# Performance work log

Hardware: AMD Instinct MI355X
Metric: run time of the kernel (lower is better)

Reference implementation:

```python
import math
import jax, jax.numpy as jnp
from jax import lax

D_MODEL = 1024
BATCH = 32
SEQ = 256
DEPTH = 4
DEC_BATCH = 4
DEC_SEQ = 1024

GRID_W = 64
N_MIXERS = 3
N_SSM_LAYERS = (DEPTH + 2) // 3
N_GMLP_LAYERS = (DEPTH + 1) // 3
N_CONV_LAYERS = DEPTH // 3

SSM_WIDTH = D_MODEL
SSM_GROUP = 16
SSM_GROUPS = SSM_WIDTH // SSM_GROUP
SSM_STATE = 64
N_DIR = 2
DT_MIN = 1e-3
DT_MAX = 1e-1

GMLP_WIDTH = 2 * D_MODEL
GMLP_CHUNK = 128
GMLP_GROUP_DIM = 128
GMLP_GROUPS = GMLP_WIDTH // GMLP_GROUP_DIM

CONV_WIDTH = 3
FFN_HIDDEN = 4 * D_MODEL
N_MOD = 6
EPS = 1e-6


def rms_norm(x, g):
    xf = x.astype(jnp.float32)
    y = xf * lax.rsqrt(jnp.mean(xf * xf, axis=-1, keepdims=True) + EPS)
    return (y * g.astype(jnp.float32)).astype(x.dtype)


def layer_norm_plain(x):
    xf = x.astype(jnp.float32)
    mu = jnp.mean(xf, axis=-1, keepdims=True)
    xc = xf - mu
    return (xc * lax.rsqrt(jnp.mean(xc * xc, axis=-1, keepdims=True) + EPS)).astype(x.dtype)


def adaln(cond, w, b):
    m = jax.nn.silu(cond) @ w + b
    return jnp.split(m[:, None, :], N_MOD, axis=-1)


def modulate(h, shift, scale):
    return h * (1.0 + scale) + shift


def grid_pos_embed(n_tokens):
    rows = n_tokens // GRID_W
    t = jnp.arange(rows * GRID_W)
    r = (t // GRID_W).astype(jnp.float32)
    col = (t % GRID_W).astype(jnp.float32)
    quarter = D_MODEL // 4
    freq = 1.0 / (10000.0 ** (jnp.arange(quarter, dtype=jnp.float32) / quarter))
    ar = r[:, None] * freq
    ac = col[:, None] * freq
    return jnp.concatenate([jnp.sin(ar), jnp.cos(ar), jnp.sin(ac), jnp.cos(ac)], axis=-1)


def cmul(ar, ai, br, bi):
    return ar * br - ai * bi, ar * bi + ai * br


def _scan_combine(e1, e2):
    a1r, a1i, b1r, b1i = e1
    a2r, a2i, b2r, b2i = e2
    ar, ai = cmul(a2r, a2i, a1r, a1i)
    br, bi = cmul(a2r, a2i, b1r, b1i)
    return ar, ai, br + b2r, bi + b2i


def zoh(lam_re, lam_im, log_dt, b_re, b_im):
    dt = jnp.exp(log_dt.astype(jnp.float32))[..., None]
    lr = lam_re.astype(jnp.float32)
    li = lam_im.astype(jnp.float32)
    mag = jnp.exp(lr * dt)
    ab_re = mag * jnp.cos(li * dt)
    ab_im = mag * jnp.sin(li * dt)
    den = lr * lr + li * li
    nr, ni = cmul(ab_re - 1.0, ab_im, lr, -li)
    f_re, f_im = nr / den, ni / den
    bb_re, bb_im = cmul(f_re[..., None], f_im[..., None], b_re.astype(jnp.float32), b_im.astype(jnp.float32))
    return ab_re, ab_im, bb_re, bb_im


def ssm_mixer(h, w_in, lam_re, lam_im, log_dt, b_re, b_im, c_re, c_im, d_skip, w_out, h0_re, h0_im):
    bsz, length, _ = h.shape
    u = (h @ w_in).astype(jnp.float32)
    ug = u.reshape(bsz, length, SSM_GROUPS, SSM_GROUP)
    ab_re, ab_im, bb_re, bb_im = zoh(lam_re, lam_im, log_dt, b_re, b_im)
    bu_re = jnp.einsum('blgp,kgnp->kblgn', ug, bb_re)
    bu_im = jnp.einsum('blgp,kgnp->kblgn', ug, bb_im)
    y = d_skip.astype(jnp.float32) * u
    states = []
    for k, rev in ((0, False), (1, True)):
        a_re = jnp.broadcast_to(ab_re[k][None, None], bu_re[k].shape)
        a_im = jnp.broadcast_to(ab_im[k][None, None], bu_im[k].shape)
        acr, aci, sr, si = lax.associative_scan(_scan_combine, (a_re, a_im, bu_re[k], bu_im[k]), reverse=rev, axis=1)
        if h0_re is not None:
            pr, pim = cmul(acr, aci, h0_re[:, k][:, None].astype(jnp.float32), h0_im[:, k][:, None].astype(jnp.float32))
            sr, si = sr + pr, si + pim
        yk = (jnp.einsum('blgn,gpn->blgp', sr, c_re[k].astype(jnp.float32))
              - jnp.einsum('blgn,gpn->blgp', si, c_im[k].astype(jnp.float32)))
        y = y + yk.reshape(bsz, length, SSM_WIDTH)
        states.append((sr, si))
    z = jax.nn.gelu(y.astype(h.dtype))
    a, g = jnp.split(z @ w_out, 2, axis=-1)
    return a * jax.nn.sigmoid(g), states[0], states[1]


def gmlp_mixer(h, w_in, w_s, b_s, w_out):
    bsz, length, _ = h.shape
    z = jax.nn.gelu(h @ w_in)
    u, v = jnp.split(z, 2, axis=-1)
    v = layer_norm_plain(v)
    vc = v.reshape(bsz, length // GMLP_CHUNK, GMLP_CHUNK, GMLP_GROUPS, GMLP_GROUP_DIM)
    s = jnp.einsum('gpq,bcqgd->bcpgd', w_s, vc) + b_s.T[None, None, :, :, None]
    return (u * s.reshape(bsz, length, GMLP_WIDTH)) @ w_out


def conv_mixer(h, w_in, conv_w, w_out):
    gb, gc, xh = jnp.split(h @ w_in, 3, axis=-1)
    y = lax.conv_general_dilated(gc * xh, conv_w[:, None, :], window_strides=(1,),
                                 padding=((CONV_WIDTH // 2, CONV_WIDTH // 2),),
                                 dimension_numbers=('NWC', 'WIO', 'NWC'),
                                 feature_group_count=D_MODEL)
    return (gb * y) @ w_out


def sqrelu_ffn(h, w1, w2):
    return jnp.square(jax.nn.relu(h @ w1)) @ w2


def setup_inputs(seed: int = 0) -> dict:
    key = jax.random.key(seed)
    ks = jax.random.split(key, 32)
    f32 = jnp.float32

    def nrm(k, shape, scale):
        return jax.random.normal(k, shape, f32) * scale

    n_idx = jnp.arange(SSM_STATE, dtype=f32)
    ssm_shape = (N_SSM_LAYERS, N_DIR, SSM_GROUPS, SSM_STATE)
    return {
        "x_prompt": nrm(ks[0], (BATCH, SEQ, D_MODEL), 1.0),
        "x_sample": nrm(ks[1], (DEC_BATCH, DEC_SEQ, D_MODEL), 1.0),
        "state_ssm_re": nrm(ks[2], (DEC_BATCH, N_SSM_LAYERS, N_DIR, SSM_GROUPS, SSM_STATE), 0.05),
        "state_ssm_im": nrm(ks[3], (DEC_BATCH, N_SSM_LAYERS, N_DIR, SSM_GROUPS, SSM_STATE), 0.05),
        "c": nrm(ks[4], (DEC_BATCH, D_MODEL), 1.0),
        "c_ctx": nrm(ks[5], (D_MODEL,), 1.0),
        "w_mod": nrm(ks[6], (DEPTH, D_MODEL, N_MOD * D_MODEL), 0.5 * D_MODEL ** -0.5),
        "b_mod": nrm(ks[7], (DEPTH, N_MOD * D_MODEL), 0.01),
        "g_mix": 1.0 + nrm(ks[8], (DEPTH, D_MODEL), 0.02),
        "g_ffn": 1.0 + nrm(ks[9], (DEPTH, D_MODEL), 0.02),
        "ffn_w1": nrm(ks[10], (DEPTH, D_MODEL, FFN_HIDDEN), D_MODEL ** -0.5),
        "ffn_w2": nrm(ks[11], (DEPTH, FFN_HIDDEN, D_MODEL), FFN_HIDDEN ** -0.5),
        "ssm_w_in": nrm(ks[12], (N_SSM_LAYERS, D_MODEL, SSM_WIDTH), D_MODEL ** -0.5),
        "ssm_lam_re": -0.5 + nrm(ks[13], ssm_shape, 0.01),
        "ssm_lam_im": math.pi * n_idx + nrm(ks[14], ssm_shape, 0.01),
        "ssm_log_dt": jax.random.uniform(ks[15], (N_SSM_LAYERS, N_DIR, SSM_GROUPS), f32,
                                         minval=math.log(DT_MIN), maxval=math.log(DT_MAX)),
        "ssm_b_re": nrm(ks[16], ssm_shape + (SSM_GROUP,), (2.0 * SSM_GROUP) ** -0.5),
        "ssm_b_im": nrm(ks[17], ssm_shape + (SSM_GROUP,), (2.0 * SSM_GROUP) ** -0.5),
        "ssm_c_re": nrm(ks[18], (N_SSM_LAYERS, N_DIR, SSM_GROUPS, SSM_GROUP, SSM_STATE), (2.0 * SSM_STATE) ** -0.5),
        "ssm_c_im": nrm(ks[19], (N_SSM_LAYERS, N_DIR, SSM_GROUPS, SSM_GROUP, SSM_STATE), (2.0 * SSM_STATE) ** -0.5),
        "ssm_d": nrm(ks[20], (N_SSM_LAYERS, SSM_WIDTH), 1.0),
        "ssm_w_out": nrm(ks[21], (N_SSM_LAYERS, SSM_WIDTH, 2 * D_MODEL), SSM_WIDTH ** -0.5),
        "gmlp_w_in": nrm(ks[22], (N_GMLP_LAYERS, D_MODEL, 2 * GMLP_WIDTH), D_MODEL ** -0.5),
        "gmlp_w_s": nrm(ks[23], (N_GMLP_LAYERS, GMLP_GROUPS, GMLP_CHUNK, GMLP_CHUNK), GMLP_CHUNK ** -0.5),
        "gmlp_b_s": 1.0 + nrm(ks[24], (N_GMLP_LAYERS, GMLP_GROUPS, GMLP_CHUNK), 0.02),
        "gmlp_w_out": nrm(ks[25], (N_GMLP_LAYERS, GMLP_WIDTH, D_MODEL), GMLP_WIDTH ** -0.5),
        "conv_w_in": nrm(ks[26], (N_CONV_LAYERS, D_MODEL, 3 * D_MODEL), D_MODEL ** -0.5),
        "conv_w": nrm(ks[27], (N_CONV_LAYERS, CONV_WIDTH, D_MODEL), CONV_WIDTH ** -0.5),
        "conv_w_out": nrm(ks[28], (N_CONV_LAYERS, D_MODEL, D_MODEL), D_MODEL ** -0.5),
        "g_final": 1.0 + nrm(ks[29], (D_MODEL,), 0.02),
    }


def reference(x_prompt, x_sample, state_ssm_re, state_ssm_im, c, c_ctx, w_mod, b_mod, g_mix, g_ffn,
              ffn_w1, ffn_w2, ssm_w_in, ssm_lam_re, ssm_lam_im, ssm_log_dt, ssm_b_re, ssm_b_im,
              ssm_c_re, ssm_c_im, ssm_d, ssm_w_out, gmlp_w_in, gmlp_w_s, gmlp_b_s, gmlp_w_out,
              conv_w_in, conv_w, conv_w_out, g_final):
    xp = x_prompt
    n_lat = x_sample.shape[1]
    xs = x_sample + grid_pos_embed(n_lat).astype(x_sample.dtype)[None]
    cond_p = c_ctx[None, :]
    new_re, new_im = [], []
    for i in range(DEPTH):
        kind, j = i % N_MIXERS, i // N_MIXERS
        mp = adaln(cond_p, w_mod[i], b_mod[i])
        ms = adaln(c, w_mod[i], b_mod[i])
        hp = modulate(rms_norm(xp, g_mix[i]), mp[0], mp[1])
        hs = modulate(rms_norm(xs, g_mix[i]), ms[0], ms[1])
        if kind == 0:
            sp = (ssm_w_in[j], ssm_lam_re[j], ssm_lam_im[j], ssm_log_dt[j], ssm_b_re[j], ssm_b_im[j],
                  ssm_c_re[j], ssm_c_im[j], ssm_d[j], ssm_w_out[j])
            op, (fr, fi), (br, bi) = ssm_mixer(hp, *sp, None, None)
            os_, _, _ = ssm_mixer(hs, *sp, state_ssm_re[:, j], state_ssm_im[:, j])
            new_re.append(jnp.stack([fr[:, -1], br[:, 0]], axis=1))
            new_im.append(jnp.stack([fi[:, -1], bi[:, 0]], axis=1))
        elif kind == 1:
            op = gmlp_mixer(hp, gmlp_w_in[j], gmlp_w_s[j], gmlp_b_s[j], gmlp_w_out[j])
            os_ = gmlp_mixer(hs, gmlp_w_in[j], gmlp_w_s[j], gmlp_b_s[j], gmlp_w_out[j])
        else:
            op = conv_mixer(hp, conv_w_in[j], conv_w[j], conv_w_out[j])
            os_ = conv_mixer(hs, conv_w_in[j], conv_w[j], conv_w_out[j])
        xp = xp + mp[2] * op.astype(xp.dtype)
        xs = xs + ms[2] * os_.astype(xs.dtype)
        xp = xp + mp[5] * sqrelu_ffn(modulate(rms_norm(xp, g_ffn[i]), mp[3], mp[4]), ffn_w1[i], ffn_w2[i])
        xs = xs + ms[5] * sqrelu_ffn(modulate(rms_norm(xs, g_ffn[i]), ms[3], ms[4]), ffn_w1[i], ffn_w2[i])
    y_prompt = rms_norm(xp, g_final)
    y_sample = rms_norm(xs, g_final)
    return (y_prompt, y_sample, jnp.stack(new_re, axis=1), jnp.stack(new_im, axis=1))
```

## Files before the change

### kernel.hip

```cpp
#include <hip/hip_runtime.h>
#include <cstdio>
#include <cstdint>
#include <hip/hip_cooperative_groups.h>
namespace mk {
namespace cg = cooperative_groups;
#define LAS __attribute__((address_space(3)))
#define GAS __attribute__((address_space(1)))
typedef unsigned short bf16_t;
typedef short bf16x8 __attribute__((ext_vector_type(8)));
typedef short s16x4 __attribute__((ext_vector_type(4)));
typedef float f32x4 __attribute__((ext_vector_type(4)));
typedef float f32x2 __attribute__((ext_vector_type(2)));
typedef unsigned u32x4 __attribute__((ext_vector_type(4)));
typedef unsigned u32x2 __attribute__((ext_vector_type(2)));

constexpr int D = 1024, M = 12288, MP = 8192, FF = 4096, NCH = 768;
constexpr float EPS = 1e-6f;
constexpr int BM = 256, BK = 64, HALF = 128, HTB = HALF * BK * 2, STAGE_BYTES = 8 * HTB, NXCD = 8, WGM = 8;

typedef __bf16 bf16x2_t __attribute__((ext_vector_type(2)));
__device__ __forceinline__ unsigned cvt_pk_bf16(float lo, float hi) { const f32x2 v = {lo, hi}; const bf16x2_t b = __builtin_convertvector(v, bf16x2_t); return __builtin_bit_cast(unsigned, b); }
__device__ __forceinline__ unsigned f2bf(float f) { unsigned u = __builtin_bit_cast(unsigned, f); return (u + 0x7fffu + ((u >> 16) & 1u)) >> 16; }
__device__ __forceinline__ float bf_lo(unsigned w) { return __uint_as_float(w << 16); }
__device__ __forceinline__ float bf_hi(unsigned w) { return __uint_as_float(w & 0xffff0000u); }
__device__ __forceinline__ float rcp_f(float x) { return __builtin_amdgcn_rcpf(x); }
__device__ __forceinline__ float rsq_f(float x) { return __builtin_amdgcn_rsqf(x); }
__device__ __forceinline__ float gelu_tanh(float x) {
    const float t = x * x * (0.044715f * -2.0f * 0.7978845608028654f * 1.4426950408889634f) + (-2.0f * 0.7978845608028654f * 1.4426950408889634f);
    return x * rcp_f(1.0f + __builtin_amdgcn_exp2f(x * t));
}
__device__ __forceinline__ float sigmoid_f(float x) { return rcp_f(1.0f + __builtin_amdgcn_exp2f(x * -1.4426950408889634f)); }
__device__ __forceinline__ int lane_id() { int r; asm volatile("v_mbcnt_lo_u32_b32 %0, -1, 0\n\tv_mbcnt_hi_u32_b32 %0, -1, %0" : "=v"(r)); return r; }
__device__ __forceinline__ int cond_of_pm(int pm) { return pm < 32 ? 0 : 1 + ((pm - 32) >> 2); }
__device__ __forceinline__ int cond_of_row(int row) { return row < MP ? 0 : 1 + ((row - MP) >> 10); }

__host__ __device__ __forceinline__ int lds_byte(int r, int c) { const int st = (r >> 4) * 2 + (c >> 5), rr = r & 15, cc = c & 31, ob = rr * 64 + cc * 2; return st * 1024 + (ob ^ (((ob >> 9) & 1) << 5)); }
__host__ __device__ __forceinline__ void stage_rc(int b, int& R, int& C) { const int st = b / 1024, sb = b % 1024, swz = sb ^ (((sb >> 9) & 1) << 5); R = (st >> 1) * 16 + swz / 64; C = (st & 1) * 32 + (swz % 64) / 2; }
__host__ __device__ __forceinline__ int perm32(int rho) { const int n = rho >> 4, i = rho & 15; return 8 * (i >> 2) + 4 * n + (i & 3); }

struct Unit { int pm, pn; };
struct Gemm { const GAS char* A; const GAS char* Bt; int K; int lda; int ldb; size_t kstepA, hstepA, tstepA; int mode; };
struct ARowMajor { static __device__ __forceinline__ unsigned voff(int R, int C, int lda) { return (unsigned)(R * lda + C) * 2u; } };
struct AGroupChunk { static __device__ __forceinline__ unsigned voff(int R, int C, int) { return (unsigned)((((C >> 4) * NCH + (R >> 4)) * 256) + (R & 15) * 16 + (C & 15)) * 2u; } };
__device__ inline Gemm gemm_rowmajor(const GAS void* A, int lda, const GAS void* Bt, int ldb, int K) {
    Gemm g; g.A = (const GAS char*)A; g.Bt = (const GAS char*)Bt; g.K = K; g.lda = lda; g.ldb = ldb; g.kstepA = BK * 2; g.hstepA = (size_t)HALF * lda * 2; g.tstepA = 2 * g.hstepA; g.mode = 0; return g; }
__device__ inline Gemm gemm_groupchunk(const GAS void* A, const GAS void* Bt, int ldb, int K) {
    Gemm g; g.A = (const GAS char*)A; g.Bt = (const GAS char*)Bt; g.K = K; g.lda = 0; g.ldb = ldb; g.kstepA = (size_t)4 * NCH * 256 * 2; g.hstepA = 8 * 256 * 2; g.tstepA = 16 * 256 * 2; g.mode = 0; return g; }
// ... 223 lines not shown
                float sr = 0.f, si = 0.f;
                if (mt == 2) { const unsigned o = ((((unsigned)sl * 2 + j) * 2 + k) * 64 + g) * 64 + n; sr = h0_re[o]; si = h0_im[o]; }
                GAS bf16_t* so = UgS + ((size_t)g * NCH + mt * 256) * 512 + 256 + k * 128 + n;
                for (int i = 0; i < len; ++i) {
                    const int row = k == 0 ? r0 + i : r0 + len - 1 - i;
                    so[(unsigned)row * 512u] = (bf16_t)f2bf(sr); so[(unsigned)row * 512u + 64u] = (bf16_t)f2bf(si);
                    const float ar = T[lidx(row, n)], ai2 = T[lidx(row, 64 + n)];
                    const float nr = lr * sr - li * si + ar, ni = lr * si + li * sr + ai2; sr = nr; si = ni;
                }
                if (mt < 2) { const unsigned o = ((((unsigned)(mt * 16 + sl) * 2 + j) * 2 + k) * 64 + g) * 64 + n; new_re[o] = sr; new_im[o] = si; }
            }
            __syncthreads();
        }
    }
};
struct EpiY {
    static constexpr bool PERM = true, AFTER_DRAIN = false;
    GAS bf16_t* Zg;
    __device__ __forceinline__ void operator()(AccRef acc, const Unit& u, int ui, const LAS unsigned char* lds, int wr, int wc, int fr, int fq) const {
        const int row0 = u.pm * BM + wr * 64 + fr, col0 = wc * 32 + 8 * fq;
#pragma unroll
        for (int ai = 0; ai < 2; ++ai)
#pragma unroll
            for (int m = 0; m < 4; ++m) { GAS bf16_t* rp = Zg + (size_t)(row0 + ai * HALF + m * 16) * 256 + col0;
#pragma unroll
                for (int bj = 0; bj < 2; ++bj) { const f32x4 v0 = acc[ai][bj][m][0], v1 = acc[ai][bj][m][1];
                    u32x4 w; w.x = cvt_pk_bf16(gelu_tanh(v0[0]), gelu_tanh(v0[1])); w.y = cvt_pk_bf16(gelu_tanh(v0[2]), gelu_tanh(v0[3]));
                    w.z = cvt_pk_bf16(gelu_tanh(v1[0]), gelu_tanh(v1[1])); w.w = cvt_pk_bf16(gelu_tanh(v1[2]), gelu_tanh(v1[3]));
                    *(GAS u32x4*)(rp + bj * HALF) = w; } }
    }
};
template <bool GATED> struct EpiRes {
    static constexpr bool PERM = true, AFTER_DRAIN = false;
    GAS float* X; GAS bf16_t* XN; GAS float* rowss_next; bool has_next;
    __device__ __forceinline__ void operator()(AccRef acc, const Unit& u, int ui, const LAS unsigned char* lds, int wr, int wc, int fr, int fq) const {
        constexpr int NB = GATED ? 1 : 2, NBATCH = 2 * NB;
        const int row0 = u.pm * BM + wr * 64 + fr, col0 = u.pn * (GATED ? HALF : BM) + wc * 32 + 8 * fq;
        const LAS float* tg = (const LAS float*)(lds + T_GATE) + ui * 256 + wc * 32 + 8 * fq; const LAS float* tn = (const LAS float*)(lds + T_GSN) + ui * 256 + wc * 32 + 8 * fq;
        f32x4 x0_[2][2], x1_[2][2], x2_[2][2];
#define RES_LOAD(dst, b_) do { const int bj_ = (b_) / 4, ai_ = ((b_) / 2) % 2, mh_ = (b_) % 2; _Pragma("unroll") for (int mm = 0; mm < 2; ++mm) { \
            const GAS float* xp = X + ((unsigned)(row0 + ai_ * HALF + (mh_ * 2 + mm) * 16) * (unsigned)D + (unsigned)(col0 + bj_ * HALF)); dst[mm][0] = *(const GAS f32x4*)xp; dst[mm][1] = *(const GAS f32x4*)(xp + 4); } } while (0)
#define RES_PROC(src, b_) do { const int bj = (b_) / 4, ai = ((b_) / 2) % 2, mh = (b_) % 2; \
            const f32x4 g0 = *(const LAS f32x4*)(tg + bj * HALF), g1 = *(const LAS f32x4*)(tg + bj * HALF + 4), n0 = *(const LAS f32x4*)(tn + bj * HALF), n1 = *(const LAS f32x4*)(tn + bj * HALF + 4); \
            _Pragma("unroll") for (int mm = 0; mm < 2; ++mm) { const int m = mh * 2 + mm; \
                const unsigned r = (unsigned)(row0 + ai * HALF + m * 16), off = r * (unsigned)D + (unsigned)(col0 + bj * HALF); \
                f32x4 v0 = acc[ai][bj][m][0], v1 = acc[ai][bj][m][1]; \
                if (GATED) { const f32x4 q0 = acc[ai][1][m][0], q1 = acc[ai][1][m][1]; \
                    _Pragma("unroll") for (int j = 0; j < 4; ++j) { v0[j] *= sigmoid_f(q0[j]); v1[j] *= sigmoid_f(q1[j]); } } \
                const f32x4 x0 = src[mm][0] + g0 * v0, x1 = src[mm][1] + g1 * v1; \
                *(GAS f32x4*)(X + off) = x0; *(GAS f32x4*)(X + off + 4) = x1; \
                if (has_next) { \
                    float a = (x0[0] * x0[0] + x0[1] * x0[1]) + (x0[2] * x0[2] + x0[3] * x0[3]) + (x1[0] * x1[0] + x1[1] * x1[1]) + (x1[2] * x1[2] + x1[3] * x1[3]); \
                    const f32x4 y0 = x0 * n0, y1 = x1 * n1; \
                    u32x4 w; w.x = cvt_pk_bf16(y0[0], y0[1]); w.y = cvt_pk_bf16(y0[2], y0[3]); w.z = cvt_pk_bf16(y1[0], y1[1]); w.w = cvt_pk_bf16(y1[2], y1[3]); \
                    *(GAS u32x4*)(XN + off) = w; \
                    a += __shfl_xor(a, 16); a += __shfl_xor(a, 32); \
                    if (fq == 0) rowss_next[r * 32u + (unsigned)(GATED ? u.pn * 4 + wc : (u.pn * 2 + bj) * 4 + wc)] = a; } } } while (0)
        constexpr int NBT = 4 * NB;
        RES_LOAD(x0_, 0); RES_LOAD(x1_, 1); RES_LOAD(x2_, 2);
        RES_PROC(x0_, 0); RES_LOAD(x0_, 3);
        RES_PROC(x1_, 1); if (NBT > 4) RES_LOAD(x1_, 4);
        RES_PROC(x2_, 2); if (NBT > 4) RES_LOAD(x2_, 5);
        RES_PROC(x0_, 3);
        if (NBT > 4) { RES_LOAD(x0_, 6); RES_PROC(x1_, 4); RES_LOAD(x1_, 7); RES_PROC(x2_, 5); RES_PROC(x0_, 6); RES_PROC(x1_, 7); }
#undef RES_LOAD
#undef RES_PROC
    }
};

#define XB_TMO      128
#define XB_XCNT(j)  (256  + 64 * (j))
#define XB_XSUB(j)  (1280 + 64 * (j))
#define XB_XGEN(j)  (2304 + 64 * (j))
#define XB_TOP      3328
#define XB_TOPGEN   3392
#define XCD_BAR_WORDS 3456
#define XB_SPIN_CAP (1u << 18)
__device__ __forceinline__ unsigned xb_ld(GAS unsigned* p)              { return __hip_atomic_load(p, __ATOMIC_RELAXED, __HIP_MEMORY_SCOPE_AGENT); }
__device__ __forceinline__ unsigned xb_add(GAS unsigned* p, unsigned v) { return __hip_atomic_fetch_add(p, v, __ATOMIC_RELAXED, __HIP_MEMORY_SCOPE_AGENT); }
__device__ __forceinline__ unsigned xb_xcc_id() { return (unsigned)__builtin_amdgcn_s_getreg((3 << 11) | 20) & 0xFu; }
#define XB_SPIN(cond, bar) do { unsigned _sp = 0; while (cond) { __builtin_amdgcn_s_sleep(1); \
    if ((++_sp & 255u) == 0u) { if (xb_ld(&(bar)[XB_TMO])) break; if (_sp > XB_SPIN_CAP) { (void)xb_add(&(bar)[XB_TMO], 1u); break; } } } } while (0)
struct XcdBarrier { GAS unsigned* bar; unsigned x; volatile LAS unsigned* st; };
__device__ __forceinline__ XcdBarrier xcd_barrier_post(GAS unsigned* bar, volatile LAS unsigned* st) {
    XcdBarrier b; b.bar = bar; b.x = xb_xcc_id(); b.st = st;
    if (threadIdx.x == 0) (void)xb_add(&bar[XB_XCNT(b.x)], 1u);
    return b;
}
__device__ __forceinline__ void xcd_barrier_complete(GAS unsigned* bar, unsigned x, unsigned& nloc, unsigned& nx) {
    const unsigned G = gridDim.x * gridDim.y * gridDim.z;
    unsigned sum, cnt, mine, sp = 0u;
    for (;;) {
        sum = 0u; cnt = 0u;
#pragma unroll 1
        for (unsigned j = 0; j < 16; ++j) { const unsigned c = xb_ld(&bar[XB_XCNT(j)]); sum += c; cnt += (c > 0u) ? 1u : 0u; }
        mine = xb_ld(&bar[XB_XCNT(x)]);
        if (sum == G) break;
// ... 16 lines not shown
        if (old + 1u == (gen + 1u) * nloc) {
            __builtin_amdgcn_fence(__ATOMIC_RELEASE, "agent");
            asm volatile("s_waitcnt vmcnt(0)" ::: "memory");
            const unsigned og = xb_add(&bar[XB_TOP], 1u);
            const unsigned tg = og / nx;
            if (og + 1u == (tg + 1u) * nx) xb_add(&bar[XB_TOPGEN], 1u);
            else XB_SPIN(xb_ld(&bar[XB_TOPGEN]) == tg, bar);
            __builtin_amdgcn_fence(__ATOMIC_ACQUIRE, "agent");
            xb_add(&bar[XB_XGEN(bx_)], 1u);
            asm volatile("s_waitcnt vmcnt(0)" ::: "memory");
        } else {
            XB_SPIN(xb_ld(&bar[XB_XGEN(bx_)]) == gen, bar);
            __builtin_amdgcn_fence(__ATOMIC_ACQUIRE, "agent");
            asm volatile("s_waitcnt vmcnt(0)" ::: "memory");
        }
    }
    __syncthreads();
}

constexpr size_t MiB = 1u << 20;
constexpr size_t WS_CTL = 0, CTL_BYTES = 2 * MiB;
constexpr int CW_BAR = 4096;
constexpr size_t WS_TAB = 2 * MiB;
constexpr size_t TAB_GSA = WS_TAB, TAB_GSB = TAB_GSA + 4 * 5 * 1024 * 4, TAB_SWA = TAB_GSB + 4 * 5 * 1024 * 4, TAB_SWB = TAB_SWA + 4 * 5 * 4096 * 4, TAB_LAMT = TAB_SWB + 4 * 5 * 4096 * 4;
static_assert(TAB_LAMT + 2 * 64 * 2 * 64 * 2 * 4 <= 4 * MiB, "tables");
constexpr size_t WS_W1 = 4 * MiB, WS_W2 = 36 * MiB, WS_SWIN = 68 * MiB, WS_SWOUT = 72 * MiB, WS_GWIN = 80 * MiB, WS_GWOUT = 88 * MiB, WS_GWS = 92 * MiB,
                 WS_CWIN = 93 * MiB, WS_CWOUT = 99 * MiB, WS_BTY = 101 * MiB, WS_BTS = 133 * MiB;
constexpr size_t WS_XN = 149 * MiB;
constexpr size_t WS_R = 173 * MiB;
constexpr size_t WS_R2 = 269 * MiB;
constexpr size_t WS_ROWSS = 317 * MiB;
constexpr size_t WS_VSTAT = 329 * MiB;
constexpr size_t WS_MODS = 335 * MiB;
constexpr size_t WS_END = 336 * MiB;

constexpr int LDS_BYTES = 147456;
constexpr int MISC_OFF = STAGE_BYTES;

struct Args { const float* in[30]; float* out; unsigned char* ws; int ph_lo, ph_hi; int mode, pad; };

__device__ __forceinline__ unsigned pk2(float lo, float hi) { return f2bf(lo) | (f2bf(hi) << 16); }
__device__ __forceinline__ float wave_sum(float v) {
#pragma unroll
    for (int o = 1; o < 64; o <<= 1) v += __shfl_xor(v, o);
    return v;
}
template <int MAP> __device__ __forceinline__ int rowmap(int n) {
    if (MAP == 1) { const int half = n >> 10, c = n & 1023; return (c >> 7) * 256 + half * 128 + (c & 127); }
    return n;
}
template <int MAP> __device__ __forceinline__ void transpose_item(const GAS float* W, int K, int N, GAS bf16_t* WT, LAS float* scr, int item, int lane) {
    const int nblk = N / 32, kb = item / nblk, nb = item % nblk, k0 = 64 * kb, n0 = 32 * nb;
    float wv[32];
#pragma unroll
    for (int i = 0; i < 32; ++i) wv[i] = W[(size_t)(k0 + 2 * i + (lane >> 5)) * N + n0 + (lane & 31)];
#pragma unroll
    for (int i = 0; i < 32; ++i) scr[(2 * i + (lane >> 5)) * 33 + (lane & 31)] = wv[i];
    asm volatile("s_waitcnt lgkmcnt(0)" ::: "memory");
    const int c = lane & 7;
#pragma unroll
    for (int j = 0; j < 4; ++j) { const int n = (lane >> 3) + 8 * j; const LAS float* s = scr + (8 * c) * 33 + n;
        u32x4 o; o.x = pk2(s[0 * 33], s[1 * 33]); o.y = pk2(s[2 * 33], s[3 * 33]); o.z = pk2(s[4 * 33], s[5 * 33]); o.w = pk2(s[6 * 33], s[7 * 33]);
        *(GAS u32x4*)(WT + (size_t)rowmap<MAP>(n0 + n) * K + k0 + 8 * c) = o; }
    asm volatile("s_waitcnt lgkmcnt(0)" ::: "memory");
}

__device__ __forceinline__ void ssm_build(const Args& a, int j, int g, int part, LAS unsigned char* lds, GAS unsigned char* ws, int tid) {
// ... 108 lines not shown
    const int cg = task % 48, l = task / 48, wave = tid >> 6, lane = tid & 63, half = lane >> 5, c4 = lane & 31;
    const GAS float* c = inp(lds, 4); const GAS float* c_ctx = inp(lds, 5); const GAS float* w_mod = inp(lds, 6); const GAS float* b_mod = inp(lds, 7);
    LAS float* sil = (LAS float*)lds;
    LAS float* red = sil + 5 * 1024;
    __syncthreads();
    for (int i = tid; i < 5 * 1024; i += 512) { const int ci = i >> 10, k = i & 1023; const float v = ci == 0 ? c_ctx[k] : c[(ci - 1) * 1024 + k]; sil[i] = v / (1.0f + expf(-v)); }
    __syncthreads();
    const GAS float* w = w_mod + ((size_t)l * 1024 + wave * 128 + half) * 6144 + cg * 128 + c4 * 4;
    f32x4 acc[5];
#pragma unroll
    for (int ci = 0; ci < 5; ++ci) acc[ci] = (f32x4){0.f, 0.f, 0.f, 0.f};
#pragma unroll 1
    for (int b = 0; b < 2; ++b) {
        f32x4 wv[32];
#pragma unroll
        for (int i = 0; i < 32; ++i) wv[i] = *(const GAS f32x4*)(w + (size_t)(b * 64 + 2 * i) * 6144);
#pragma unroll
        for (int i = 0; i < 32; ++i) { const int k = wave * 128 + b * 64 + 2 * i + half;
#pragma unroll
            for (int ci = 0; ci < 5; ++ci) acc[ci] += wv[i] * sil[ci * 1024 + k]; }
    }
#pragma unroll
    for (int ci = 0; ci < 5; ++ci) {
#pragma unroll
        for (int q = 0; q < 4; ++q) acc[ci][q] += __shfl_xor(acc[ci][q], 32);
        if (half == 0) *(LAS f32x4*)(red + (wave * 5 + ci) * 128 + c4 * 4) = acc[ci]; }
    __syncthreads();
    for (int i = tid; i < 5 * 128; i += 512) { const int ci = i >> 7, cc = i & 127; float t = 0.f;
#pragma unroll
        for (int wv2 = 0; wv2 < 8; ++wv2) t += red[(wv2 * 5 + ci) * 128 + cc];
        mods[((size_t)l * 5 + ci) * 6144 + cg * 128 + cc] = t + b_mod[l * 6144 + cg * 128 + cc]; }
}

__device__ __forceinline__ void xinit_row(const LAS unsigned char* lds, GAS float* X, int row, int lane) {
    GAS f32x4* o = (GAS f32x4*)(X + (size_t)row * D) + lane;
    if (row < MP) { const GAS f32x4* s = (const GAS f32x4*)(inp(lds, 0) + (size_t)row * D) + lane;
#pragma unroll
        for (int q = 0; q < 4; ++q) o[64 * q] = s[64 * q];
        return; }
    const GAS f32x4* s = (const GAS f32x4*)(inp(lds, 1) + (size_t)(row - MP) * D) + lane;
    const int t = (row - MP) & 1023; const float rr = (float)(t >> 6), cc = (float)(t & 63);
    float freq[4];
#pragma unroll
    for (int e = 0; e < 4; ++e) freq[e] = expf(-(float)(4 * lane + e) * (9.210340371976184f / 256.0f));
    f32x4 v[4];
#pragma unroll
    for (int q = 0; q < 4; ++q) v[q] = s[64 * q];
#pragma unroll
    for (int e = 0; e < 4; ++e) { float sr, cr, sc, cc2; sincosf(rr * freq[e], &sr, &cr); sincosf(cc * freq[e], &sc, &cc2); v[0][e] += sr; v[1][e] += cr; v[2][e] += sc; v[3][e] += cc2; }
#pragma unroll
    for (int q = 0; q < 4; ++q) o[64 * q] = v[q];
}


__device__ __forceinline__ void sw_job(const GAS float* mods, int l, int sidx, const GAS bf16_t* WT, int N, GAS float* dst, int dld, int wv, int nw, int lane) {
    float sh[5][16];
#pragma unroll
    for (int ci = 0; ci < 5; ++ci) { const GAS float* sp = mods + ((size_t)l * 5 + ci) * 6144 + sidx * 1024 + lane * 16;
#pragma unroll
        for (int q = 0; q < 4; ++q) { const f32x4 v = *(const GAS f32x4*)(sp + 4 * q); sh[ci][4 * q] = v[0]; sh[ci][4 * q + 1] = v[1]; sh[ci][4 * q + 2] = v[2]; sh[ci][4 * q + 3] = v[3]; } }
    for (int r = wv * 8; r < N; r += nw * 8) {
        u32x4 w0[8], w1[8];
#pragma unroll
        for (int nn = 0; nn < 8; ++nn) { w0[nn] = *(const GAS u32x4*)(WT + (size_t)(r + nn) * D + lane * 16); w1[nn] = *(const GAS u32x4*)(WT + (size_t)(r + nn) * D + lane * 16 + 8); }
#pragma unroll
        for (int nn = 0; nn < 8; ++nn) {
            const float wf[16] = {bf_lo(w0[nn].x), bf_hi(w0[nn].x), bf_lo(w0[nn].y), bf_hi(w0[nn].y), bf_lo(w0[nn].z), bf_hi(w0[nn].z), bf_lo(w0[nn].w), bf_hi(w0[nn].w),
                                  bf_lo(w1[nn].x), bf_hi(w1[nn].x), bf_lo(w1[nn].y), bf_hi(w1[nn].y), bf_lo(w1[nn].z), bf_hi(w1[nn].z), bf_lo(w1[nn].w), bf_hi(w1[nn].w)};
#pragma unroll
            for (int ci = 0; ci < 5; ++ci) { float t = 0.f;
#pragma unroll
                for (int q = 0; q < 16; ++q) t += wf[q] * sh[ci][q];
                t = wave_sum(t);
                if (lane == 0) dst[ci * dld + r + nn] = t; }
        }
    }
}
__device__ __forceinline__ void sw_mix_job(GAS unsigned char* ws, const GAS float* mods, int l, int wv, int nw, int lane) {
    GAS float* swA = (GAS float*)(ws + TAB_SWA);
    if (l == 0) sw_job(mods, 0, 0, (const GAS bf16_t*)(ws + WS_SWIN), 1024, swA, 1024, wv, nw, lane);
    else if (l == 1) sw_job(mods, 1, 0, (const GAS bf16_t*)(ws + WS_GWIN), 4096, swA + 1 * 5 * 4096, 4096, wv, nw, lane);
    else if (l == 2) sw_job(mods, 2, 0, (const GAS bf16_t*)(ws + WS_CWIN), 3072, swA + 2 * 5 * 4096, 3072, wv, nw, lane);
    else sw_job(mods, 3, 0, (const GAS bf16_t*)(ws + WS_SWIN) + (size_t)D * D, 1024, swA + 3 * 5 * 4096, 1024, wv, nw, lane);
}
// ... 22 lines not shown
#define GMODE(g) g.mode = args.mode
#else
#define GMODE(g)
#endif
#ifndef MK_ALLCG
#define MK_ALLCG 0
#endif
__global__ void __launch_bounds__(512, 2) fwd(Args args) {
    extern __shared__ __attribute__((aligned(16))) unsigned char lds_raw[];
    LAS unsigned char* lds_k = (LAS unsigned char*)lds_raw;
    volatile LAS unsigned* MISC = (volatile LAS unsigned*)(lds_k + MISC_OFF);
    const int tid = threadIdx.x, lane = tid & 63, wave = __builtin_amdgcn_readfirstlane(tid >> 6);
    const int G = gridDim.x, bx = blockIdx.x;
    GAS unsigned* ctl = (GAS unsigned*)((GAS unsigned char*)args.ws + WS_CTL);
    for (int u = tid; u < 64; u += 512) MISC[u] = 0u;
    if (tid == 0) { LAS unsigned long long* pt = (LAS unsigned long long*)(lds_k + PTR_OFF);
#pragma unroll
        for (int k = 0; k < 30; ++k) pt[k] = (unsigned long long)args.in[k];
        pt[30] = (unsigned long long)args.out; pt[31] = (unsigned long long)args.ws; }
    __syncthreads();
    (void)xcd_barrier_post(ctl + CW_BAR, MISC + 8);
#ifdef MK_RANGE
    const int lo = args.ph_lo, hi = args.ph_hi;
#else
    constexpr int lo = 0, hi = 23;
#endif
    int ph = 0;
#define IN_PH (lo <= ph && ph < hi)
#define SEAM() do { if (IN_PH && ph + 1 < hi) { if (ph == 0 || MK_ALLCG) cg::this_grid().sync(); else { LAS unsigned char* lds_s_ = lds_k; asm volatile("" : "+s"(lds_s_)); XcdBarrier b_; b_.bar = (GAS unsigned*)((GAS unsigned char*)ldsptr(lds_s_, 31) + WS_CTL) + CW_BAR; b_.x = xb_xcc_id(); b_.st = (volatile LAS unsigned*)(lds_s_ + MISC_OFF) + 8; xcd_barrier(b_, wave == 0 && lane_id() == 0); } } ++ph; } while (0)

#define PH_PTRS() LAS unsigned char* lds = lds_k; asm volatile("" : "+s"(lds)); GAS unsigned char* ws = (GAS unsigned char*)ldsptr(lds, 31); asm volatile("" : "+s"(ws)); \
    int tid_o_ = wave * 64 + lane_id(); asm volatile("" : "+v"(tid_o_)); const int tid = tid_o_, lane = tid_o_ & 63; (void)tid; (void)lane; \
    const int vcu = (G % 8 == 0) ? (bx % 8) * (G / 8) + bx / 8 : bx, gw = vcu * 8 + wave, NGW = G * 8; (void)vcu; (void)gw; (void)NGW; \
    GAS float* X = (GAS float*)ldsptr(lds, 30); GAS bf16_t* XN = (GAS bf16_t*)(ws + WS_XN); GAS float* mods = (GAS float*)(ws + WS_MODS); \
    GAS float* gsA = (GAS float*)(ws + TAB_GSA); GAS float* gsB = (GAS float*)(ws + TAB_GSB); GAS float* swA = (GAS float*)(ws + TAB_SWA); GAS float* swB = (GAS float*)(ws + TAB_SWB); \
    GAS float* rowss = (GAS float*)(ws + WS_ROWSS); GAS float* vstat = (GAS float*)(ws + WS_VSTAT); \
    GAS bf16_t* Hb = (GAS bf16_t*)(ws + WS_R); GAS bf16_t* UgS = (GAS bf16_t*)(ws + WS_R); GAS float* Sloc = (GAS float*)(ws + WS_R + 48 * MiB); GAS bf16_t* Zg = (GAS bf16_t*)(ws + WS_R + 48 * MiB); GAS bf16_t* A2 = (GAS bf16_t*)(ws + WS_R2); \
    (void)X; (void)XN; (void)mods; (void)gsA; (void)gsB; (void)swA; (void)swB; (void)rowss; (void)vstat; (void)Hb; (void)UgS; (void)Sloc; (void)Zg; (void)A2;
#define PH_LAYER() const GAS float* rs_mix = rowss + (size_t)(2 * layer) * M * 32; GAS float* rs_ffn = rowss + (size_t)(2 * layer + 1) * M * 32; GAS float* rs_next = rowss + (size_t)((2 * layer + 2) & 7) * M * 32; \
    const GAS float* modl = mods + (size_t)layer * 5 * 6144; (void)rs_mix; (void)rs_ffn; (void)rs_next; (void)modl;

#define SIDE_IDS() const int swv = (bx - 192) * 8 + wave, snw = (G - 192) * 8; LAS float* scr = (LAS float*)(lds + wave * 16384); (void)scr; (void)swv; (void)snw
    if (IN_PH) { PH_PTRS();
#ifdef MK_RANGE
        const int pm_ = args.mode;
#else
        constexpr int pm_ = 0;
#endif
        if (bx < 128) { if (pm_ != 2) ssm_build(args, 0, bx & 63, bx >> 6, lds, ws, tid); } else { if (pm_ != 3) for (int t = bx - 128; t < 192; t += 128) mods_task(args, mods, lds, t, tid); }
        __syncthreads();
        if (bx >= 128 && pm_ != 4) { LAS float* scr = (LAS float*)(lds + wave * 16384); const int wv = (bx - 128) * 8 + wave, nw = (G - 128) * 8;
            convert_items(lds, ws, scr, IT_W1, I_W1, wv, nw, lane); convert_items(lds, ws, scr, IT_W2, I_W2, wv, nw, lane);
            convert_items(lds, ws, scr, IT_SI, I_SI, wv, nw, lane); convert_items(lds, ws, scr, IT_SO, I_SO, wv, nw, lane); }
        if (pm_ != 5 && bx >= 64) for (int row = (bx - 64) * 8 + wave; row < M; row += (G - 64) * 8) xinit_row(lds, X, row, lane);
    }
    SEAM();
    if (IN_PH) { PH_PTRS();
        for (int i = gw * 64 + lane; i < 4 * 5 * 1024; i += NGW * 64) { const int l = i / 5120, ci = (i / 1024) % 5, c = i & 1023;
            const GAS float* md = mods + ((size_t)l * 5 + ci) * 6144;
            gsA[i] = inp(lds, 8)[l * 1024 + c] * (1.0f + md[1024 + c]); gsB[i] = inp(lds, 9)[l * 1024 + c] * (1.0f + md[4 * 1024 + c]); }
        sw_mix_job(ws, mods, 0, gw, NGW, lane);
        for (int row = gw; row < M; row += 3 * NGW) {
            const GAS float* gm = inp(lds, 8);
            f32x4 v[3][4];
#pragma unroll
            for (int rr = 0; rr < 3; ++rr)
#pragma unroll
                for (int q = 0; q < 4; ++q) v[rr][q] = ((const GAS f32x4*)(X + (size_t)(row + rr * NGW) * D) + lane)[64 * q];
#pragma unroll
            for (int rr = 0; rr < 3; ++rr) {
                const int r = row + rr * NGW, ci = cond_of_row(r); const GAS float* md = mods + ((size_t)0 * 5 + ci) * 6144;
                float t = 0.f;
#pragma unroll
                for (int q = 0; q < 4; ++q) t += (v[rr][q][0] * v[rr][q][0] + v[rr][q][1] * v[rr][q][1]) + (v[rr][q][2] * v[rr][q][2] + v[rr][q][3] * v[rr][q][3]);
                t = wave_sum(t);
                if (lane < 32) rowss[(size_t)r * 32 + lane] = lane == 0 ? t : 0.f;
                GAS u32x2* o = (GAS u32x2*)(XN + (size_t)r * D) + lane;
#pragma unroll
                for (int q = 0; q < 4; ++q) { const int c = 256 * q + 4 * lane; const f32x4 gg = *(const GAS f32x4*)(gm + c), sc = *(const GAS f32x4*)(md + 1024 + c);
                    const f32x4 y = v[rr][q] * gg * (sc + 1.0f); u32x2 w; w.x = cvt_pk_bf16(y[0], y[1]); w.y = cvt_pk_bf16(y[2], y[3]); o[64 * q] = w; }
            }
        }
    }
    SEAM();
#pragma unroll 1
    for (int layer = 0; layer < 4; ++layer) {
        const int kind = layer % 3, j = layer / 3;
        if (kind == 0) {
            if (IN_PH) { PH_PTRS(); PH_LAYER(); Gemm g = gemm_rowmajor(XN, D, (const GAS bf16_t*)(ws + WS_SWIN) + (size_t)j * D * D, D, D); GMODE(g); StaticOrder S; S.init(M, D, G, bx);
                fill_tables_in(lds, S, rs_mix, swA + layer * 5 * 4096, 1024, tid); EpiU E{UgS}; gemm_phase<EpiU, ARowMajor, StaticOrder>(lds, g, S, E, wave);
                if (bx >= 192) { SIDE_IDS(); sw_ffn_job(ws, mods, layer, swv, snw, lane); if (layer == 0) convert_items(lds, ws, scr, IT_GI, I_GI, swv, snw, lane); } }
            SEAM();
            if (IN_PH) { PH_PTRS(); PH_LAYER(); SsmOrder S{G, bx};
                { Gemm g = gemm_rowmajor(UgS, 512, (const GAS bf16_t*)(ws + WS_BTS) + (size_t)j * 64 * 256 * 256, 256, 256); GMODE(g);
                  EpiScan E{UgS, (const GAS float*)(ws + TAB_LAMT), inp(lds, 2), inp(lds, 3), (GAS float*)ldsptr(lds, 30) + (size_t)M * D, (GAS float*)ldsptr(lds, 30) + (size_t)M * D + 32 * 2 * 2 * 64 * 64, j};
                  gemm_phase<EpiScan, ARowMajor, SsmOrder>(lds, g, S, E, wave); }
                asm volatile("s_waitcnt vmcnt(0)" ::: "memory"); __syncthreads(); __builtin_amdgcn_fence(__ATOMIC_ACQUIRE, "agent"); asm volatile("s_waitcnt vmcnt(0)" ::: "memory"); __syncthreads();
                { Gemm g = gemm_rowmajor(UgS, 512, (const GAS bf16_t*)(ws + WS_BTY) + (size_t)j * 64 * 256 * 512, 512, 512); GMODE(g);
                  EpiY E{Zg}; gemm_phase<EpiY, ARowMajor, SsmOrder>(lds, g, S, E, wave); }
                if (layer == 0 && bx >= 192) { SIDE_IDS(); convert_items(lds, ws, scr, IT_GO, I_GO + I_CI + I_CO, swv, snw, lane);
                    const GAS float* s_ = inp(lds, 23); GAS bf16_t* d_ = (GAS bf16_t*)(ws + WS_GWS);
// ... 72 lines not shown
                    for (int q = 0; q < 8; ++q) y[q] = 0.f;
#pragma unroll
                    for (int w = 0; w < 3; ++w) { const int tt = t + w - 1; if (tt < 0 || tt >= L) continue;
                        const u32x4 gc = *(const GAS u32x4*)(pr + (ptrdiff_t)(w - 1) * 3072 + 1024), xh = *(const GAS u32x4*)(pr + (ptrdiff_t)(w - 1) * 3072 + 2048);
                        const f32x4 k0 = *(const GAS f32x4*)(cw + w * 1024 + c8), k1 = *(const GAS f32x4*)(cw + w * 1024 + c8 + 4);
                        y[0] += k0[0] * bf_lo(gc.x) * bf_lo(xh.x); y[1] += k0[1] * bf_hi(gc.x) * bf_hi(xh.x); y[2] += k0[2] * bf_lo(gc.y) * bf_lo(xh.y); y[3] += k0[3] * bf_hi(gc.y) * bf_hi(xh.y);
                        y[4] += k1[0] * bf_lo(gc.z) * bf_lo(xh.z); y[5] += k1[1] * bf_hi(gc.z) * bf_hi(xh.z); y[6] += k1[2] * bf_lo(gc.w) * bf_lo(xh.w); y[7] += k1[3] * bf_hi(gc.w) * bf_hi(xh.w); }
                    const u32x4 gb = *(const GAS u32x4*)pr;
                    u32x4 o; o.x = cvt_pk_bf16(bf_lo(gb.x) * y[0], bf_hi(gb.x) * y[1]); o.y = cvt_pk_bf16(bf_lo(gb.y) * y[2], bf_hi(gb.y) * y[3]);
                    o.z = cvt_pk_bf16(bf_lo(gb.z) * y[4], bf_hi(gb.z) * y[5]); o.w = cvt_pk_bf16(bf_lo(gb.w) * y[6], bf_hi(gb.w) * y[7]);
                    *(GAS u32x4*)(A2 + (size_t)row * D + c8) = o;
                }
            }
            SEAM();
            if (IN_PH) { PH_PTRS(); PH_LAYER(); Gemm g = gemm_rowmajor(A2, D, (const GAS bf16_t*)(ws + WS_CWOUT), D, D); GMODE(g); StaticOrder S; S.init(M, D, G, bx);
                fill_tables_res<256>(lds, S, modl + 2 * 1024, gsB + layer * 5 * 1024, tid); EpiRes<false> E{X, XN, rs_ffn, true}; gemm_phase<EpiRes<false>, ARowMajor, StaticOrder>(lds, g, S, E, wave); }
            SEAM();
        }
        if (IN_PH) { PH_PTRS(); PH_LAYER(); Gemm g = gemm_rowmajor(XN, D, (const GAS bf16_t*)(ws + WS_W1) + (size_t)layer * D * FF, D, D); GMODE(g); StaticOrder S; S.init(M, FF, G, bx);
            fill_tables_in(lds, S, rs_ffn, swB + layer * 5 * 4096, 4096, tid); EpiIn<1, 4096> E{Hb, nullptr}; gemm_phase<EpiIn<1, 4096>, ARowMajor, StaticOrder>(lds, g, S, E, wave); }
        SEAM();
        if (IN_PH) { PH_PTRS(); PH_LAYER(); Gemm g = gemm_rowmajor(Hb, FF, (const GAS bf16_t*)(ws + WS_W2) + (size_t)layer * D * FF, FF, FF); GMODE(g); StaticOrder S; S.init(M, D, G, bx);
            fill_tables_res<256>(lds, S, modl + 5 * 1024, layer < 3 ? gsA + (layer + 1) * 5 * 1024 : (const GAS float*)nullptr, tid); EpiRes<false> E{X, XN, rs_next, layer < 3}; gemm_phase<EpiRes<false>, ARowMajor, StaticOrder>(lds, g, S, E, wave);
            if (layer < 3 && bx >= 192) { SIDE_IDS();
                if (layer == 0) { convert_items(lds, ws, scr, IT_W1 + 1 * I_W1, I_W1, swv, snw, lane); convert_items(lds, ws, scr, IT_W2 + 1 * I_W2, I_W2, swv, snw, lane); sw_mix_job(ws, mods, 1, swv, snw, lane); }
                else if (layer == 1) { convert_items(lds, ws, scr, IT_W2 + 2 * I_W2, I_W2, swv, snw, lane); convert_items(lds, ws, scr, IT_SI + I_SI, I_SI, swv, snw, lane); convert_items(lds, ws, scr, IT_SO + I_SO, I_SO, swv, snw, lane);
                    sw_mix_job(ws, mods, 2, swv, snw, lane); sw_ffn_job(ws, mods, 2, swv, snw, lane); }
                else { ssm_build(args, 1, bx - 192, 0, lds, ws, tid);
                    convert_items(lds, ws, scr, IT_W1 + 3 * I_W1, I_W1, swv, snw, lane); convert_items(lds, ws, scr, IT_W2 + 3 * I_W2, I_W2, swv, snw, lane); sw_mix_job(ws, mods, 3, swv, snw, lane); } } }
        SEAM();
    }
    if (IN_PH) { PH_PTRS();
        const GAS float* gf = inp(lds, 29);
        for (int row = gw; row < M; row += 3 * NGW) {
            f32x4 v[3][4];
#pragma unroll
            for (int rr = 0; rr < 3; ++rr)
#pragma unroll
                for (int q = 0; q < 4; ++q) v[rr][q] = ((const GAS f32x4*)(X + (size_t)(row + rr * NGW) * D) + lane)[64 * q];
            f32x4 gq[4];
#pragma unroll
            for (int q = 0; q < 4; ++q) gq[q] = *(const GAS f32x4*)(gf + 256 * q + 4 * lane);
#pragma unroll
            for (int rr = 0; rr < 3; ++rr) { float t = 0.f;
#pragma unroll
                for (int q = 0; q < 4; ++q) t += (v[rr][q][0] * v[rr][q][0] + v[rr][q][1] * v[rr][q][1]) + (v[rr][q][2] * v[rr][q][2] + v[rr][q][3] * v[rr][q][3]);
                t = wave_sum(t); const float r0 = rsq_f(t * (1.0f / D) + EPS);
                GAS f32x4* xr = (GAS f32x4*)(X + (size_t)(row + rr * NGW) * D) + lane;
#pragma unroll
                for (int q = 0; q < 4; ++q) xr[64 * q] = v[rr][q] * r0 * gq[q]; }
        }
    }
    ++ph;
#undef IN_PH
#undef SEAM
}

static bool launch(void* const* d_in, float* out, unsigned char* ws, int lo, int hi, hipStream_t stream, int mode = 0) {
    static int grid = 0;
    if (grid == 0) {
        int dev = 0, cus = 0, per_cu = 0;
        if (hipGetDevice(&dev) != hipSuccess || hipDeviceGetAttribute(&cus, hipDeviceAttributeMultiprocessorCount, dev) != hipSuccess) { grid = -1; return false; }
        if (hipFuncSetAttribute((const void*)fwd, hipFuncAttributeMaxDynamicSharedMemorySize, LDS_BYTES) != hipSuccess) { fprintf(stderr, "hipFuncSetAttribute failed\n"); grid = -1; return false; }
        if (hipOccupancyMaxActiveBlocksPerMultiprocessor(&per_cu, (const void*)fwd, 512, LDS_BYTES) != hipSuccess || per_cu < 1) { fprintf(stderr, "occupancy query: %d\n", per_cu); (void)hipGetLastError(); per_cu = 1; }
        grid = cus;
    }
    if (grid < 0) return false;
    Args a{};
    for (int i = 0; i < 30; ++i) a.in[i] = (const float*)d_in[i];
    a.out = out; a.ws = ws; a.ph_lo = lo; a.ph_hi = hi; a.mode = mode;
    void* kargs[] = {&a};
    const hipError_t e = hipLaunchCooperativeKernel((const void*)fwd, dim3(grid), dim3(512), kargs, LDS_BYTES, stream);
    if (e != hipSuccess) { fprintf(stderr, "cooperative launch failed: %s (grid %d)\n", hipGetErrorString(e), grid); return false; }
    return true;
}
}
extern "C" void kernel_launch(void* const* d_in, const int* in_sizes, int n_in, void* d_out, int out_size, void* d_ws, size_t ws_size, hipStream_t stream) {
    if (n_in != 30 || ws_size < mk::WS_END) { fprintf(stderr, "kernel_launch: unexpected n_in %d / ws %zu\n", n_in, ws_size); return; }
    (void)hipMemsetAsync((char*)d_ws + mk::WS_CTL, 0, mk::CTL_BYTES, stream);
    mk::launch(d_in, (float*)d_out, (unsigned char*)d_ws, 0, 23, stream);
}
```

Baseline: 1.765 ms.

## Store residual stream in fp16 workspace instead of fp32 output buffer

The residual stream X moves from an fp32 buffer (the output tensor) to a new fp16 buffer in the workspace. Residual epilogues, the initialization and the final norm now read and write half-width data, and the final RMSNorm writes fp32 results to the output. This halves the residual read/write traffic in every layer's epilogue. In exchange it loses precision in the residual accumulation across layers, which may exceed tolerance, and fp16 range limits could overflow on large activations.

```diff
diff --git a/kernel.hip b/kernel.hip
--- a/kernel.hip
+++ b/kernel.hip
@@ -13,6 +13,10 @@
 typedef float f32x2 __attribute__((ext_vector_type(2)));
 typedef unsigned u32x4 __attribute__((ext_vector_type(4)));
 typedef unsigned u32x2 __attribute__((ext_vector_type(2)));
+typedef _Float16 h16_t;
+typedef _Float16 h16x4 __attribute__((ext_vector_type(4)));
+typedef _Float16 h16x8 __attribute__((ext_vector_type(8)));
+typedef float f32x8 __attribute__((ext_vector_type(8)));
 
 constexpr int D = 1024, M = 12288, MP = 8192, FF = 4096, NCH = 768;
 constexpr float EPS = 1e-6f;
@@ -302,23 +306,24 @@
 };
 template <bool GATED> struct EpiRes {
     static constexpr bool PERM = true, AFTER_DRAIN = false;
-    GAS float* X; GAS bf16_t* XN; GAS float* rowss_next; bool has_next;
+    GAS h16_t* X; GAS bf16_t* XN; GAS float* rowss_next; bool has_next;
     __device__ __forceinline__ void operator()(AccRef acc, const Unit& u, int ui, const LAS unsigned char* lds, int wr, int wc, int fr, int fq) const {
-        constexpr int NB = GATED ? 1 : 2, NBATCH = 2 * NB;
+        constexpr int NB = GATED ? 1 : 2;
         const int row0 = u.pm * BM + wr * 64 + fr, col0 = u.pn * (GATED ? HALF : BM) + wc * 32 + 8 * fq;
         const LAS float* tg = (const LAS float*)(lds + T_GATE) + ui * 256 + wc * 32 + 8 * fq; const LAS float* tn = (const LAS float*)(lds + T_GSN) + ui * 256 + wc * 32 + 8 * fq;
-        f32x4 x0_[2][2], x1_[2][2], x2_[2][2];
-#define RES_LOAD(dst, b_) do { const int bj_ = (b_) / 4, ai_ = ((b_) / 2) % 2, mh_ = (b_) % 2; _Pragma("unroll") for (int mm = 0; mm < 2; ++mm) { \
-            const GAS float* xp = X + ((unsigned)(row0 + ai_ * HALF + (mh_ * 2 + mm) * 16) * (unsigned)D + (unsigned)(col0 + bj_ * HALF)); dst[mm][0] = *(const GAS f32x4*)xp; dst[mm][1] = *(const GAS f32x4*)(xp + 4); } } while (0)
-#define RES_PROC(src, b_) do { const int bj = (b_) / 4, ai = ((b_) / 2) % 2, mh = (b_) % 2; \
+        h16x8 xa[4], xb[4];
+#define RES_LOAD(dst, b_) do { const int bj_ = (b_) / 2, ai_ = (b_) % 2; _Pragma("unroll") for (int m = 0; m < 4; ++m) \
+            dst[m] = *(const GAS h16x8*)(X + ((unsigned)(row0 + ai_ * HALF + m * 16) * (unsigned)D + (unsigned)(col0 + bj_ * HALF))); } while (0)
+#define RES_PROC(src, b_) do { const int bj = (b_) / 2, ai = (b_) % 2; \
             const f32x4 g0 = *(const LAS f32x4*)(tg + bj * HALF), g1 = *(const LAS f32x4*)(tg + bj * HALF + 4), n0 = *(const LAS f32x4*)(tn + bj * HALF), n1 = *(const LAS f32x4*)(tn + bj * HALF + 4); \
-            _Pragma("unroll") for (int mm = 0; mm < 2; ++mm) { const int m = mh * 2 + mm; \
+            _Pragma("unroll") for (int m = 0; m < 4; ++m) { \
                 const unsigned r = (unsigned)(row0 + ai * HALF + m * 16), off = r * (unsigned)D + (unsigned)(col0 + bj * HALF); \
                 f32x4 v0 = acc[ai][bj][m][0], v1 = acc[ai][bj][m][1]; \
                 if (GATED) { const f32x4 q0 = acc[ai][1][m][0], q1 = acc[ai][1][m][1]; \
                     _Pragma("unroll") for (int j = 0; j < 4; ++j) { v0[j] *= sigmoid_f(q0[j]); v1[j] *= sigmoid_f(q1[j]); } } \
-                const f32x4 x0 = src[mm][0] + g0 * v0, x1 = src[mm][1] + g1 * v1; \
-                *(GAS f32x4*)(X + off) = x0; *(GAS f32x4*)(X + off + 4) = x1; \
+                const f32x8 xo = __builtin_convertvector(src[m], f32x8); \
+                const f32x4 x0 = (f32x4){xo[0], xo[1], xo[2], xo[3]} + g0 * v0, x1 = (f32x4){xo[4], xo[5], xo[6], xo[7]} + g1 * v1; \
+                *(GAS h16x8*)(X + off) = __builtin_convertvector(((f32x8){x0[0], x0[1], x0[2], x0[3], x1[0], x1[1], x1[2], x1[3]}), h16x8); \
                 if (has_next) { \
                     float a = (x0[0] * x0[0] + x0[1] * x0[1]) + (x0[2] * x0[2] + x0[3] * x0[3]) + (x1[0] * x1[0] + x1[1] * x1[1]) + (x1[2] * x1[2] + x1[3] * x1[3]); \
                     const f32x4 y0 = x0 * n0, y1 = x1 * n1; \
@@ -326,13 +331,11 @@
                     *(GAS u32x4*)(XN + off) = w; \
                     a += __shfl_xor(a, 16); a += __shfl_xor(a, 32); \
                     if (fq == 0) rowss_next[r * 32u + (unsigned)(GATED ? u.pn * 4 + wc : (u.pn * 2 + bj) * 4 + wc)] = a; } } } while (0)
-        constexpr int NBT = 4 * NB;
-        RES_LOAD(x0_, 0); RES_LOAD(x1_, 1); RES_LOAD(x2_, 2);
-        RES_PROC(x0_, 0); RES_LOAD(x0_, 3);
-        RES_PROC(x1_, 1); if (NBT > 4) RES_LOAD(x1_, 4);
-        RES_PROC(x2_, 2); if (NBT > 4) RES_LOAD(x2_, 5);
-        RES_PROC(x0_, 3);
-        if (NBT > 4) { RES_LOAD(x0_, 6); RES_PROC(x1_, 4); RES_LOAD(x1_, 7); RES_PROC(x2_, 5); RES_PROC(x0_, 6); RES_PROC(x1_, 7); }
+        RES_LOAD(xa, 0); RES_LOAD(xb, 1);
+        RES_PROC(xa, 0);
+        if (NB > 1) RES_LOAD(xa, 2);
+        RES_PROC(xb, 1);
+        if (NB > 1) { RES_LOAD(xb, 3); RES_PROC(xa, 2); RES_PROC(xb, 3); }
 #undef RES_LOAD
 #undef RES_PROC
     }
@@ -415,7 +418,8 @@
 constexpr size_t WS_ROWSS = 317 * MiB;
 constexpr size_t WS_VSTAT = 329 * MiB;
 constexpr size_t WS_MODS = 335 * MiB;
-constexpr size_t WS_END = 336 * MiB;
+constexpr size_t WS_X16 = 336 * MiB;
+constexpr size_t WS_END = 360 * MiB;
 
 constexpr int LDS_BYTES = 147456;
 constexpr int MISC_OFF = STAGE_BYTES;
@@ -590,11 +594,11 @@
         mods[((size_t)l * 5 + ci) * 6144 + cg * 128 + cc] = t + b_mod[l * 6144 + cg * 128 + cc]; }
 }
 
-__device__ __forceinline__ void xinit_row(const LAS unsigned char* lds, GAS float* X, int row, int lane) {
-    GAS f32x4* o = (GAS f32x4*)(X + (size_t)row * D) + lane;
+__device__ __forceinline__ void xinit_row(const LAS unsigned char* lds, GAS h16_t* X, int row, int lane) {
+    GAS h16x4* o = (GAS h16x4*)(X + (size_t)row * D) + lane;
     if (row < MP) { const GAS f32x4* s = (const GAS f32x4*)(inp(lds, 0) + (size_t)row * D) + lane;
 #pragma unroll
-        for (int q = 0; q < 4; ++q) o[64 * q] = s[64 * q];
+        for (int q = 0; q < 4; ++q) o[64 * q] = __builtin_convertvector(s[64 * q], h16x4);
         return; }
     const GAS f32x4* s = (const GAS f32x4*)(inp(lds, 1) + (size_t)(row - MP) * D) + lane;
     const int t = (row - MP) & 1023; const float rr = (float)(t >> 6), cc = (float)(t & 63);
@@ -607,7 +611,7 @@
 #pragma unroll
     for (int e = 0; e < 4; ++e) { float sr, cr, sc, cc2; sincosf(rr * freq[e], &sr, &cr); sincosf(cc * freq[e], &sc, &cc2); v[0][e] += sr; v[1][e] += cr; v[2][e] += sc; v[3][e] += cc2; }
 #pragma unroll
-    for (int q = 0; q < 4; ++q) o[64 * q] = v[q];
+    for (int q = 0; q < 4; ++q) o[64 * q] = __builtin_convertvector(v[q], h16x4);
 }
 
 
@@ -696,7 +700,7 @@
 #define PH_PTRS() LAS unsigned char* lds = lds_k; asm volatile("" : "+s"(lds)); GAS unsigned char* ws = (GAS unsigned char*)ldsptr(lds, 31); asm volatile("" : "+s"(ws)); \
     int tid_o_ = wave * 64 + lane_id(); asm volatile("" : "+v"(tid_o_)); const int tid = tid_o_, lane = tid_o_ & 63; (void)tid; (void)lane; \
     const int vcu = (G % 8 == 0) ? (bx % 8) * (G / 8) + bx / 8 : bx, gw = vcu * 8 + wave, NGW = G * 8; (void)vcu; (void)gw; (void)NGW; \
-    GAS float* X = (GAS float*)ldsptr(lds, 30); GAS bf16_t* XN = (GAS bf16_t*)(ws + WS_XN); GAS float* mods = (GAS float*)(ws + WS_MODS); \
+    GAS h16_t* X = (GAS h16_t*)(ws + WS_X16); GAS bf16_t* XN = (GAS bf16_t*)(ws + WS_XN); GAS float* mods = (GAS float*)(ws + WS_MODS); \
     GAS float* gsA = (GAS float*)(ws + TAB_GSA); GAS float* gsB = (GAS float*)(ws + TAB_GSB); GAS float* swA = (GAS float*)(ws + TAB_SWA); GAS float* swB = (GAS float*)(ws + TAB_SWB); \
     GAS float* rowss = (GAS float*)(ws + WS_ROWSS); GAS float* vstat = (GAS float*)(ws + WS_VSTAT); \
     GAS bf16_t* Hb = (GAS bf16_t*)(ws + WS_R); GAS bf16_t* UgS = (GAS bf16_t*)(ws + WS_R); GAS float* Sloc = (GAS float*)(ws + WS_R + 48 * MiB); GAS bf16_t* Zg = (GAS bf16_t*)(ws + WS_R + 48 * MiB); GAS bf16_t* A2 = (GAS bf16_t*)(ws + WS_R2); \
@@ -730,7 +734,7 @@
 #pragma unroll
             for (int rr = 0; rr < 3; ++rr)
 #pragma unroll
-                for (int q = 0; q < 4; ++q) v[rr][q] = ((const GAS f32x4*)(X + (size_t)(row + rr * NGW) * D) + lane)[64 * q];
+                for (int q = 0; q < 4; ++q) v[rr][q] = __builtin_convertvector(((const GAS h16x4*)(X + (size_t)(row + rr * NGW) * D) + lane)[64 * q], f32x4);
 #pragma unroll
             for (int rr = 0; rr < 3; ++rr) {
                 const int r = row + rr * NGW, ci = cond_of_row(r); const GAS float* md = mods + ((size_t)0 * 5 + ci) * 6144;
@@ -869,12 +873,13 @@
     }
     if (IN_PH) { PH_PTRS();
         const GAS float* gf = inp(lds, 29);
+        GAS float* Y = (GAS float*)ldsptr(lds, 30);
         for (int row = gw; row < M; row += 3 * NGW) {
             f32x4 v[3][4];
 #pragma unroll
             for (int rr = 0; rr < 3; ++rr)
 #pragma unroll
-                for (int q = 0; q < 4; ++q) v[rr][q] = ((const GAS f32x4*)(X + (size_t)(row + rr * NGW) * D) + lane)[64 * q];
+                for (int q = 0; q < 4; ++q) v[rr][q] = __builtin_convertvector(((const GAS h16x4*)(X + (size_t)(row + rr * NGW) * D) + lane)[64 * q], f32x4);
             f32x4 gq[4];
 #pragma unroll
             for (int q = 0; q < 4; ++q) gq[q] = *(const GAS f32x4*)(gf + 256 * q + 4 * lane);
@@ -883,9 +888,9 @@
 #pragma unroll
                 for (int q = 0; q < 4; ++q) t += (v[rr][q][0] * v[rr][q][0] + v[rr][q][1] * v[rr][q][1]) + (v[rr][q][2] * v[rr][q][2] + v[rr][q][3] * v[rr][q][3]);
                 t = wave_sum(t); const float r0 = rsq_f(t * (1.0f / D) + EPS);
-                GAS f32x4* xr = (GAS f32x4*)(X + (size_t)(row + rr * NGW) * D) + lane;
-#pragma unroll
-                for (int q = 0; q < 4; ++q) xr[64 * q] = v[rr][q] * r0 * gq[q]; }
+                GAS f32x4* yr = (GAS f32x4*)(Y + (size_t)(row + rr * NGW) * D) + lane;
+#pragma unroll
+                for (int q = 0; q < 4; ++q) yr[64 * q] = v[rr][q] * r0 * gq[q]; }
         }
     }
     ++ph;
```

Result: faster. 1.655 ms (-6.3%).
